# Optimization experiments

Measured on AMD Instinct MI355X. Metric: run time of the kernel, lower is better.

Reference implementation:

```python
"""Hybrid diffusion / flow-matching backbone: DEPTH layers with parallel head groups.

Each layer applies an adaLN-modulated RMSNorm, then ONE combined input projection whose
columns are split among three token mixers running side by side on the same normalised input:
  A) differential attention (6 heads, 2-D axial rotary),
  B) chunked spatial-gating MLP (gMLP style, 4 channel groups, 128-position chunks, bidirectional),
  C) multi-head latent attention (6 heads, low-rank q / kv compression, decoupled 2-D rotary key).
Head-group outputs are concatenated and sent through ONE output projection, gated residual add,
then an adaLN-modulated RMSNorm + squared-ReLU MLP, gated residual add.
Context tokens are an un-noised prefix through the same weights, modulated by c_ctx; they read
only context, latent tokens read context + latent in one softmax. Final RMSNorm on the latent stream.

Inputs: x (BATCH, SEQ, D_MODEL), c (BATCH, D_MODEL), ctx (BATCH, CTX_LEN, D_MODEL), c_ctx (D_MODEL,),
plus per-layer parameters stacked on a leading DEPTH axis.
Output: (BATCH, SEQ, D_MODEL) latent stream.
"""
import math
import jax, jax.numpy as jnp
from jax import lax
import numpy as np

D_MODEL = 2048
BATCH = 4
SEQ = 2048
DEPTH = 2

CTX_LEN = 256
GRID_W = 64
Q_BLOCK = 128
EPS = 1e-6
ROPE_THETA = 10000.0

DA_HEADS = 6
DA_QK_DIM = 64
DA_V_DIM = 2 * DA_QK_DIM
DA_WIDTH = DA_HEADS * DA_V_DIM
DA_QK_COLS = DA_HEADS * 2 * DA_QK_DIM
DA_SCALE = DA_QK_DIM ** -0.5

GM_GROUPS = 4
GM_CH = 128
GM_CHUNK = 128
GM_WIDTH = GM_GROUPS * GM_CH

MLA_HEADS = 6
MLA_Q_RANK = 512
MLA_KV_RANK = 512
MLA_NOPE = 128
MLA_ROPE = 64
MLA_V = 128
MLA_WIDTH = MLA_HEADS * MLA_V
MLA_SCALE = (MLA_NOPE + MLA_ROPE) ** -0.5

ROT_DIM = 64
MIX_WIDTH = DA_WIDTH + GM_WIDTH + MLA_WIDTH
IN_SIZES = (DA_QK_COLS, DA_QK_COLS, DA_WIDTH, GM_WIDTH, GM_WIDTH, MLA_Q_RANK, MLA_KV_RANK, MLA_ROPE)
IN_COLS = sum(IN_SIZES)
D_FF = 4 * D_MODEL


def rms_norm(x, g):
    xf = x.astype(jnp.float32)
    y = xf * lax.rsqrt(jnp.mean(xf * xf, axis=-1, keepdims=True) + EPS)
    return (y * g.astype(jnp.float32)).astype(x.dtype)


def modulate(h, shift, scale):
    return h * (1.0 + scale) + shift


def axial_rope_tables(rows):
    row = jnp.repeat(jnp.arange(rows, dtype=jnp.float32), GRID_W)
    col = jnp.tile(jnp.arange(GRID_W, dtype=jnp.float32), rows)
    n_f = ROT_DIM // 4
    inv = ROPE_THETA ** (-jnp.arange(n_f, dtype=jnp.float32) / n_f)
    ang = jnp.concatenate([row[:, None] * inv, col[:, None] * inv], axis=-1)
    return jnp.cos(ang), jnp.sin(ang)


def apply_rope(x, cos, sin):
    extra = x.ndim - 3
    cs = cos.reshape(cos.shape[:1] + (1,) * extra + cos.shape[1:]).astype(x.dtype)
    sn = sin.reshape(sin.shape[:1] + (1,) * extra + sin.shape[1:]).astype(x.dtype)
    xp = x.reshape(x.shape[:-1] + (x.shape[-1] // 2, 2))
    x0, x1 = xp[..., 0], xp[..., 1]
    return jnp.stack([x0 * cs - x1 * sn, x0 * sn + x1 * cs], axis=-1).reshape(x.shape)


def split_in(z):
    offs = [int(o) for o in np.cumsum(IN_SIZES)[:-1]]
    return jnp.split(z, offs, axis=-1)


def over_query_blocks(fn, *qs):
    b, n = qs[0].shape[:2]
    nb = n // Q_BLOCK
    blocks = tuple(jnp.moveaxis(q.reshape((b, nb, Q_BLOCK) + q.shape[2:]), 1, 0) for q in qs)
    out = lax.map(lambda blk: fn(*blk), blocks)
    out = jnp.moveaxis(out, 0, 1)
    return out.reshape((b, n) + out.shape[3:])


def diff_attention(q, k, v, lam, scale):
    s = jnp.einsum('bqhcd,bkhcd->bhcqk', q, k).astype(jnp.float32) * scale
    p = jax.nn.softmax(s, axis=-1)
    w = p[:, :, 0] - lam * p[:, :, 1]
    return jnp.einsum('bhqk,bkhd->bqhd', w.astype(v.dtype), v)


def mla_attention(q_nope, q_rope, k_nope, k_rope, v, scale):
    s = (jnp.einsum('bqhd,bkhd->bhqk', q_nope, k_nope)
         + jnp.einsum('bqhr,bkr->bhqk', q_rope, k_rope)).astype(jnp.float32) * scale
    p = jax.nn.softmax(s, axis=-1).astype(v.dtype)
    return jnp.einsum('bhqk,bkhd->bqhd', p, v)


def chunk_spatial_gating(u, v, w_spatial, b_spatial):
    b, n = u.shape[:2]
    vb = v.reshape(b, n // GM_CHUNK, GM_CHUNK, GM_GROUPS, GM_CH)
    mixed = jnp.einsum('gpq,bmqgc->bmpgc', w_spatial, vb) + b_spatial.T[None, None, :, :, None]
    return (u * mixed.reshape(b, n, GM_GROUPS, GM_CH)).reshape(b, n, GM_WIDTH)


def keys_values(z, g_mla_kv, w_mla_ukv, rope):
    b, n, _ = z.shape
    _, k, v, _, _, _, ckv, kr = split_in(z)
    k = k.reshape(b, n, DA_HEADS, 2, DA_QK_DIM)
    v = v.reshape(b, n, DA_HEADS, DA_V_DIM)
    kv = (rms_norm(ckv, g_mla_kv) @ w_mla_ukv).reshape(b, n, MLA_HEADS, MLA_NOPE + MLA_V)
    k_nope, v_mla = kv[..., :MLA_NOPE], kv[..., MLA_NOPE:]
    if rope is not None:
        cos, sin = rope
        k = apply_rope(k, cos, sin)
        kr = apply_rope(kr, cos, sin)
    return k, v, k_nope, kr, v_mla


def queries_and_gating(z, g_gm_v, w_spatial, b_spatial, g_mla_q, w_mla_uq, rope):
    b, n, _ = z.shape
    q, _, _, gu, gv, cq, _, _ = split_in(z)
    q = q.reshape(b, n, DA_HEADS, 2, DA_QK_DIM)
    qm = (rms_norm(cq, g_mla_q) @ w_mla_uq).reshape(b, n, MLA_HEADS, MLA_NOPE + MLA_ROPE)
    q_nope, q_rope = qm[..., :MLA_NOPE], qm[..., MLA_NOPE:]
    if rope is not None:
        cos, sin = rope
        q = apply_rope(q, cos, sin)
        q_rope = apply_rope(q_rope, cos, sin)
    u = jax.nn.gelu(gu, approximate=False).reshape(b, n, GM_GROUPS, GM_CH)
    v = rms_norm(jax.nn.gelu(gv, approximate=False).reshape(b, n, GM_GROUPS, GM_CH), g_gm_v)
    gated = chunk_spatial_gating(u, v, w_spatial, b_spatial)
    return q, q_nope, q_rope, gated


def diff_head_out(o, g_da_sub, lam_init):
    b, n = o.shape[:2]
    return (rms_norm(o, g_da_sub) * (1.0 - lam_init)).reshape(b, n, DA_WIDTH)


def sq_relu_mlp(h, w_fc1, w_fc2):
    return jnp.square(jax.nn.relu(h @ w_fc1)) @ w_fc2


def setup_inputs(seed: int = 0) -> dict:
    key = jax.random.key(seed)
    ks = jax.random.split(key, 25)
    f32 = jnp.float32

    def nrm(k, shape, scale):
        return jax.random.normal(k, shape, f32) * scale

    def gain(k, shape):
        return 1.0 + 0.02 * jax.random.normal(k, shape, f32)

    return {
        'x': nrm(ks[0], (BATCH, SEQ, D_MODEL), 1.0),
        'c': nrm(ks[1], (BATCH, D_MODEL), 1.0),
        'ctx': nrm(ks[2], (BATCH, CTX_LEN, D_MODEL), 1.0),
        'c_ctx': nrm(ks[3], (D_MODEL,), 1.0),
        'w_mod': nrm(ks[4], (DEPTH, D_MODEL, 6 * D_MODEL), 0.5 * D_MODEL ** -0.5),
        'b_mod': nrm(ks[5], (DEPTH, 6 * D_MODEL), 0.01),
        'g_norm_mix': gain(ks[6], (DEPTH, D_MODEL)),
        'g_norm_mlp': gain(ks[7], (DEPTH, D_MODEL)),
        'w_in': nrm(ks[8], (DEPTH, D_MODEL, IN_COLS), D_MODEL ** -0.5),
        'lam_q1': nrm(ks[9], (DEPTH, DA_QK_DIM), 0.1),
        'lam_k1': nrm(ks[10], (DEPTH, DA_QK_DIM), 0.1),
        'lam_q2': nrm(ks[11], (DEPTH, DA_QK_DIM), 0.1),
        'lam_k2': nrm(ks[12], (DEPTH, DA_QK_DIM), 0.1),
        'g_da_sub': gain(ks[13], (DEPTH, DA_V_DIM)),
        'g_gm_v': gain(ks[14], (DEPTH, GM_GROUPS, GM_CH)),
        'w_spatial': nrm(ks[15], (DEPTH, GM_GROUPS, GM_CHUNK, GM_CHUNK), GM_CHUNK ** -0.5),
        'b_spatial': gain(ks[16], (DEPTH, GM_GROUPS, GM_CHUNK)),
        'g_mla_q': gain(ks[17], (DEPTH, MLA_Q_RANK)),
        'w_mla_uq': nrm(ks[18], (DEPTH, MLA_Q_RANK, MLA_HEADS * (MLA_NOPE + MLA_ROPE)), MLA_Q_RANK ** -0.5),
        'g_mla_kv': gain(ks[19], (DEPTH, MLA_KV_RANK)),
        'w_mla_ukv': nrm(ks[20], (DEPTH, MLA_KV_RANK, MLA_HEADS * (MLA_NOPE + MLA_V)), MLA_KV_RANK ** -0.5),
        'w_out': nrm(ks[21], (DEPTH, MIX_WIDTH, D_MODEL), MIX_WIDTH ** -0.5),
        'w_fc1': nrm(ks[22], (DEPTH, D_MODEL, D_FF), D_MODEL ** -0.5),
        'w_fc2': nrm(ks[23], (DEPTH, D_FF, D_MODEL), D_FF ** -0.5),
        'g_final': gain(ks[24], (D_MODEL,)),
    }


def reference(x, c, ctx, c_ctx, w_mod, b_mod, g_norm_mix, g_norm_mlp, w_in,
              lam_q1, lam_k1, lam_q2, lam_k2, g_da_sub, g_gm_v, w_spatial, b_spatial,
              g_mla_q, w_mla_uq, g_mla_kv, w_mla_ukv, w_out, w_fc1, w_fc2, g_final):
    n = x.shape[1]
    rows = n // GRID_W
    rope = axial_rope_tables(rows)
    xc = ctx
    sc_lat = jax.nn.silu(c)
    sc_ctx = jax.nn.silu(c_ctx)

    for l in range(DEPTH):
        update_ctx = l < DEPTH - 1
        lam_init = 0.8 - 0.6 * math.exp(-0.3 * l)
        f32 = jnp.float32
        lam = (jnp.exp(jnp.sum(lam_q1[l].astype(f32) * lam_k1[l].astype(f32)))
               - jnp.exp(jnp.sum(lam_q2[l].astype(f32) * lam_k2[l].astype(f32))) + lam_init)

        mod = sc_lat @ w_mod[l] + b_mod[l]
        mod_c = sc_ctx @ w_mod[l] + b_mod[l]
        sh1, sc1, gt1, sh2, sc2, gt2 = jnp.split(mod[:, None, :], 6, axis=-1)
        csh1, csc1, cgt1, csh2, csc2, cgt2 = jnp.split(mod_c, 6, axis=-1)

        h = modulate(rms_norm(x, g_norm_mix[l]), sh1, sc1)
        hc = modulate(rms_norm(xc, g_norm_mix[l]), csh1, csc1)
        z = h @ w_in[l]
        zc = hc @ w_in[l]

        k, v, kn, kr, vm = keys_values(z, g_mla_kv[l], w_mla_ukv[l], rope)
        kc, vc, knc, krc, vmc = keys_values(zc, g_mla_kv[l], w_mla_ukv[l], None)
        q, qn, qr, gated = queries_and_gating(z, g_gm_v[l], w_spatial[l], b_spatial[l],
                                              g_mla_q[l], w_mla_uq[l], rope)

        k_all = jnp.concatenate([kc, k], axis=1)
        v_all = jnp.concatenate([vc, v], axis=1)
        kn_all = jnp.concatenate([knc, kn], axis=1)
        kr_all = jnp.concatenate([krc, kr], axis=1)
        vm_all = jnp.concatenate([vmc, vm], axis=1)
        o_da = over_query_blocks(lambda qb: diff_attention(qb, k_all, v_all, lam, DA_SCALE), q)
        o_mla = over_query_blocks(
            lambda qnb, qrb: mla_attention(qnb, qrb, kn_all, kr_all, vm_all, MLA_SCALE), qn, qr)
        heads = jnp.concatenate([diff_head_out(o_da, g_da_sub[l], lam_init), gated,
                                 o_mla.reshape(o_mla.shape[0], n, MLA_WIDTH)], axis=-1)
        x = x + gt1 * (heads @ w_out[l])

        h2 = modulate(rms_norm(x, g_norm_mlp[l]), sh2, sc2)
        x = x + gt2 * sq_relu_mlp(h2, w_fc1[l], w_fc2[l])

        if update_ctx:
            qc, qnc, qrc, gated_c = queries_and_gating(zc, g_gm_v[l], w_spatial[l], b_spatial[l],
                                                       g_mla_q[l], w_mla_uq[l], None)
            o_da_c = diff_attention(qc, kc, vc, lam, DA_SCALE)
            o_mla_c = mla_attention(qnc, qrc, knc, krc, vmc, MLA_SCALE)
            heads_c = jnp.concatenate([diff_head_out(o_da_c, g_da_sub[l], lam_init), gated_c,
                                       o_mla_c.reshape(o_mla_c.shape[0], CTX_LEN, MLA_WIDTH)], axis=-1)
            xc = xc + cgt1 * (heads_c @ w_out[l])
            h2c = modulate(rms_norm(xc, g_norm_mlp[l]), csh2, csc2)
            xc = xc + cgt2 * sq_relu_mlp(h2c, w_fc1[l], w_fc2[l])

    return rms_norm(x, g_final)
```

## Files before the change

### kernel.hip

```cpp
#include <hip/hip_runtime.h>
#include <hip/hip_cooperative_groups.h>
#include <cstdio>
#include <cstdint>
namespace cg = cooperative_groups;
namespace pg8 {
#define PG8_LAS __attribute__((address_space(3)))
typedef unsigned short bf16_t;
typedef short bf16x8 __attribute__((ext_vector_type(8)));
typedef float f32x4 __attribute__((ext_vector_type(4)));
typedef unsigned u32x4 __attribute__((ext_vector_type(4)));
constexpr int BM = 256, BK = 64, HALF = 128, HTB = HALF * BK * 2  , STAGE_BYTES = 8 * HTB, NXCD = 8, WGM = 8;

__host__ __device__ __forceinline__ int lds_byte(int r, int c) { const int st = (r >> 4) * 2 + (c >> 5), rr = r & 15, cc = c & 31, ob = rr * 64 + cc * 2; return st * 1024 + (ob ^ (((ob >> 9) & 1) << 5)); }
__host__ __device__ __forceinline__ void stage_rc(int b, int& R, int& C) { const int st = b / 1024, sb = b % 1024, swz = sb ^ (((sb >> 9) & 1) << 5); R = (st >> 1) * 16 + swz / 64; C = (st & 1) * 32 + (swz % 64) / 2; }
__host__ __device__ __forceinline__ int perm32(int rho) { const int n = rho >> 4, i = rho & 15; return 8 * (i >> 2) + 4 * n + (i & 3); }

struct Unit { int pm, pn, k0, ks; };
struct Gemm { const bf16_t* A; const bf16_t* Bt; int M, N, K, ld; };

__device__ __forceinline__ unsigned cvt_pk_bf16(float lo, float hi) { unsigned r; asm volatile("v_cvt_pk_bf16_f32 %0, %1, %2" : "=v"(r) : "v"(lo), "v"(hi)); return r; }
typedef float f32x2 __attribute__((ext_vector_type(2)));
__device__ __forceinline__ f32x2 gelu_pk(f32x2 v) {
    const f32x2 av = __builtin_elementwise_abs(v), d = av * 0.2316418882f + 1.0f;
    f32x2 t; t.x = __builtin_amdgcn_rcpf(d.x); t.y = __builtin_amdgcn_rcpf(d.y);
// ... 235 lines not shown
    asm volatile("s_waitcnt lgkmcnt(0)" ::: "memory");
    const float* W = inp<I_WMOD>() + ((size_t)l * DM + kc * 64) * MODW + nc * 256 + lane * 4;
    f32x4 acc[5];
#pragma unroll
    for (int bb = 0; bb < 5; ++bb) acc[bb] = (f32x4){0.f, 0.f, 0.f, 0.f};
#pragma unroll 8
    for (int kk = 0; kk < 64; ++kk) { const f32x4 w = *(const f32x4*)(W + (size_t)kk * MODW);
#pragma unroll
        for (int bb = 0; bb < 5; ++bb) acc[bb] += w * scr[bb * 64 + kk]; }
    float* P = WSP(float, WS_MODP) + ((size_t)(l * 32 + kc) * 5) * MODW + nc * 256 + lane * 4;
#pragma unroll
    for (int bb = 0; bb < 5; ++bb) *(f32x4*)(P + (size_t)bb * MODW) = acc[bb];
    asm volatile("s_waitcnt lgkmcnt(0)" ::: "memory");
}

__device__ __forceinline__ void p0_prologue(const Args& A, const Frame& F) {
    int tid_ = threadIdx.x; asm volatile("" : "+v"(tid_)); const int ptid = tid_, plane = ptid & 63, pwave = __builtin_amdgcn_readfirstlane(ptid >> 6);
    LAS float* scr = (LAS float*)(F.lds + pwave * 16384);
    const int gw = F.vcu * NWAVES + pwave, NGW = F.G * NWAVES;
    constexpr int I_MOD = DEPTH * 32 * 48;
    constexpr int T_IN = (DM / 64) * (NZ / 32), T_OUT = (DM / 64) * (DM / 32), T_FC1 = (DM / 64) * (FF / 32), T_FC2 = (FF / 64) * (DM / 32), T_UQ = (RANK / 64) * (NUQ / 32), T_UKV = (RANK / 64) * (NUKV / 32);
    constexpr int T_L = T_IN + T_OUT + T_FC1 + T_FC2 + T_UQ + T_UKV;
    constexpr int NITEMS = I_MOD + DEPTH * T_L;
    for (int it = gw; it < NITEMS; it += NGW) {
        if (it < I_MOD) { p0_mod_item(A, F, scr, it, plane); continue; }
        int r = it - I_MOD; const int l = r / T_L; r -= l * T_L;
        if (r < T_IN)  { p0_transpose_item(inp<I_WIN>() + (size_t)l * DM * NZ, DM, NZ, WSP(bf16, WS_WIN) + (size_t)l * NZP * DM, nullptr, scr, r, plane); continue; } r -= T_IN;
        if (r < T_OUT) { p0_transpose_item(inp<I_WOUT>() + (size_t)l * DM * DM, DM, DM, WSP(bf16, WS_WOUT) + (size_t)l * DM * DM, nullptr, scr, r, plane); continue; } r -= T_OUT;
        if (r < T_FC1) { p0_transpose_item(inp<I_WFC1>() + (size_t)l * DM * FF, DM, FF, WSP(bf16, WS_WFC1) + (size_t)l * FF * DM, nullptr, scr, r, plane); continue; } r -= T_FC1;
        if (r < T_FC2) { p0_transpose_item(inp<I_WFC2>() + (size_t)l * FF * DM, FF, DM, WSP(bf16, WS_WFC2) + (size_t)l * DM * FF, nullptr, scr, r, plane); continue; } r -= T_FC2;
        if (r < T_UQ)  { p0_transpose_item(inp<I_WUQ>() + (size_t)l * RANK * NUQ, RANK, NUQ, WSP(bf16, WS_WUQ) + (size_t)l * NUQP * RANK, inp<I_GMQ>() + l * RANK, scr, r, plane); continue; } r -= T_UQ;
        p0_transpose_item(inp<I_WUKV>() + (size_t)l * RANK * NUKV, RANK, NUKV, WSP(bf16, WS_WUKV) + (size_t)l * NUKV * RANK, inp<I_GMKV>() + l * RANK, scr, r, plane);
    }
    const int gt = F.vcu * NTHR + ptid, NGT = F.G * NTHR;
    for (int i = gt; i < DEPTH * (NZP - NZ) * DM / 8; i += NGT) { const int l = i / ((NZP - NZ) * DM / 8), r = i % ((NZP - NZ) * DM / 8);
        *(u32x4*)(WSP(bf16, WS_WIN) + ((size_t)l * NZP + NZ) * DM + (size_t)r * 8) = (u32x4){0u, 0u, 0u, 0u}; }
    for (int i = gt; i < DEPTH * (NUQP - NUQ) * RANK / 8; i += NGT) { const int l = i / ((NUQP - NUQ) * RANK / 8), r = i % ((NUQP - NUQ) * RANK / 8);
        *(u32x4*)(WSP(bf16, WS_WUQ) + ((size_t)l * NUQP + NUQ) * RANK + (size_t)r * 8) = (u32x4){0u, 0u, 0u, 0u}; }
    for (int i = gt; i < DEPTH * 4 * 128 * 128 / 8; i += NGT) { const f32x4 a = *(const f32x4*)(inp<I_WSP>() + (size_t)i * 8), b = *(const f32x4*)(inp<I_WSP>() + (size_t)i * 8 + 4);
        *(u32x4*)(WSP(bf16, WS_WSP) + (size_t)i * 8) = pack8(a, b); }
    if (gt < 64 * 16) { const int pos = gt >> 4, f = gt & 15; const float inv = powf(10000.0f, -(float)f / 16.0f); const float ang = (float)pos * inv;
        WSP(float, WS_ROPE)[gt] = cosf(ang); WSP(float, WS_ROPE)[1024 + gt] = sinf(ang); }
    if (gt < 64 * DEPTH) {
        const int l = gt >> 6; const float a = inp<I_LQ1>()[l * 64 + plane] * inp<I_LK1>()[l * 64 + plane], b = inp<I_LQ2>()[l * 64 + plane] * inp<I_LK2>()[l * 64 + plane];
        const float sa = wave_sum(a), sb = wave_sum(b); const float lam_init = 0.8f - 0.6f * expf(-0.3f * (float)l);
        if (plane == 0) WSP(float, WS_SCAL)[l] = expf(sa) - expf(sb) + lam_init;
    }
}
// ... 69 lines not shown
    __device__ __forceinline__ void done(const pg8::Unit&) const {}
};

__device__ __forceinline__ void rope8(f32x4& v0, f32x4& v1, const float* ropetab, int pos, int f0) {
    const f32x4 c = *(const f32x4*)(ropetab + pos * 16 + f0), s = *(const f32x4*)(ropetab + 1024 + pos * 16 + f0);
    const f32x4 a = v0, b = v1;
    v0[0] = a[0] * c[0] - a[1] * s[0]; v0[1] = a[0] * s[0] + a[1] * c[0]; v0[2] = a[2] * c[1] - a[3] * s[1]; v0[3] = a[2] * s[1] + a[3] * c[1];
    v1[0] = b[0] * c[2] - b[1] * s[2]; v1[1] = b[0] * s[2] + b[1] * c[2]; v1[2] = b[2] * c[3] - b[3] * s[3]; v1[3] = b[2] * s[3] + b[3] * c[3];
}
__device__ __forceinline__ f32x4 gelu4(f32x4 v) { const f32x2 a = pg8::gelu_pk((f32x2){v[0], v[1]}), b = pg8::gelu_pk((f32x2){v[2], v[3]}); return (f32x4){a.x, a.y, b.x, b.y}; }
__device__ __forceinline__ float ss8(f32x4 a, f32x4 b) { return (a[0] * a[0] + a[1] * a[1]) + (a[2] * a[2] + a[3] * a[3]) + (b[0] * b[0] + b[1] * b[1]) + (b[2] * b[2] + b[3] * b[3]); }

struct EpiZ {
    static constexpr bool PERM = true, AFTER_DRAIN = false;
    unsigned char* ws; const float* ropetab;
    __device__ __forceinline__ void operator()(const f32x4 (&acc)[2][2][4][2], const pg8::Unit& u, int wr, int wc, int fr, int fq) const {
        const int pn = u.pn;
#pragma unroll
        for (int ai = 0; ai < 2; ++ai)
#pragma unroll
            for (int m = 0; m < 4; ++m) {
                const int row = u.pm * 256 + ai * 128 + wr * 64 + m * 16 + fr;
                const int b = row / TOK, rr = row - b * TOK; const bool lat = rr >= CTX; const int t = rr - CTX, prow = (t >> 6) & 31, pcol = t & 63;
                float ssq = 0.f;
#pragma unroll
                for (int bj = 0; bj < 2; ++bj) {
                    const int colt = bj * 128 + wc * 32 + 8 * fq;
                    f32x4 v0 = acc[ai][bj][m][0], v1 = acc[ai][bj][m][1];
                    if (pn < 6) {
                        if (lat) { const int j0 = (colt & 63) >> 1; rope8(v0, v1, ropetab, j0 < 16 ? prow : pcol, j0 & 15); }
                        if (pn < 3) { v0 *= DA_QS; v1 *= DA_QS; *(u32x4*)((bf16*)(ws + WS_QDA) + (size_t)row * 768 + pn * 256 + colt) = pack8(v0, v1); }
// ... 20 lines not shown
                        }
                    }
                }
                if (pn >= 13 && pn < 17) {
                    ssq += __shfl_xor(ssq, 16); ssq += __shfl_xor(ssq, 32);
                    if (fq == 0) { if (pn < 15) ((float*)(ws + WS_CQSS))[(size_t)row * 8 + (pn - 13) * 4 + wc] = ssq; else ((float*)(ws + WS_CKVSS))[(size_t)row * 8 + (pn - 15) * 4 + wc] = ssq; }
                }
            }
    }
};
__device__ __forceinline__ float rstd8(const float* p, float inv_n) { const f32x4 a = *(const f32x4*)p, b = *(const f32x4*)(p + 4); return 1.0f / sqrtf(((a[0] + a[1]) + (a[2] + a[3]) + (b[0] + b[1]) + (b[2] + b[3])) * inv_n + EPS); }

struct EpiKV {
    static constexpr bool PERM = true, AFTER_DRAIN = false;
    unsigned char* ws;
    __device__ __forceinline__ void operator()(const f32x4 (&acc)[2][2][4][2], const pg8::Unit& u, int wr, int wc, int fr, int fq) const {
#pragma unroll
        for (int ai = 0; ai < 2; ++ai)
#pragma unroll
            for (int m = 0; m < 4; ++m) {
                const int row = u.pm * 256 + ai * 128 + wr * 64 + m * 16 + fr;
                const float rs = rstd8((const float*)(ws + WS_CKVSS) + (size_t)row * 8, 1.f / RANK);
                const int c = wc * 32 + 8 * fq;
                *(u32x4*)((bf16*)(ws + WS_KMLA) + (size_t)row * 1152 + u.pn * 192 + c) = pack8(acc[ai][0][m][0] * rs, acc[ai][0][m][1] * rs);
                *(u32x4*)((bf16*)(ws + WS_VMLA) + (size_t)row * 768 + u.pn * 128 + c) = pack8(acc[ai][1][m][0] * rs, acc[ai][1][m][1] * rs);
            }
    }
};
struct EpiQ {
    static constexpr bool PERM = true, AFTER_DRAIN = false;
    unsigned char* ws; const float* ropetab;
    __device__ __forceinline__ void operator()(const f32x4 (&acc)[2][2][4][2], const pg8::Unit& u, int wr, int wc, int fr, int fq) const {
#pragma unroll
        for (int ai = 0; ai < 2; ++ai)
#pragma unroll
            for (int m = 0; m < 4; ++m) {
                const int row = u.pm * 256 + ai * 128 + wr * 64 + m * 16 + fr;
                const int b = row / TOK, rr = row - b * TOK; const bool lat = rr >= CTX; const int t = rr - CTX, prow = (t >> 6) & 31, pcol = t & 63;
                const float rs = rstd8((const float*)(ws + WS_CQSS) + (size_t)row * 8, 1.f / RANK) * MLA_QS;
#pragma unroll
                for (int bj = 0; bj < 2; ++bj) {
                    const int col = u.pn * 256 + bj * 128 + wc * 32 + 8 * fq;
                    if (col < NUQ) {
                        f32x4 v0 = acc[ai][bj][m][0] * rs, v1 = acc[ai][bj][m][1] * rs;
                        const int hd = col / 192, i = col - hd * 192;
                        if (lat && i >= 128) { const int j0 = (i - 128) >> 1; rope8(v0, v1, ropetab, j0 < 16 ? prow : pcol, j0 & 15); }
                        *(u32x4*)((bf16*)(ws + WS_QMLA) + (size_t)row * 1152 + col) = pack8(v0, v1);
                    }
                }
            }
    }
};
struct EpiResid {
    static constexpr bool PERM = true, AFTER_DRAIN = false;
    unsigned char* ws; const float* xin; const float* cin; const float* gate; bool from_inputs;
    __device__ __forceinline__ void operator()(const f32x4 (&acc)[2][2][4][2], const pg8::Unit& u, int wr, int wc, int fr, int fq) const {
        const int b = u.pm / 9; const bool isctx = (u.pm - b * 9) == 0; const int bsel = isctx ? 4 : b;
        const float* gp = gate + (size_t)bsel * MODW + u.pn * 256 + wc * 32 + 8 * fq;
        f32x4 g[2][2];
#pragma unroll
        for (int bj = 0; bj < 2; ++bj) { g[bj][0] = *(const f32x4*)(gp + bj * 128); g[bj][1] = *(const f32x4*)(gp + bj * 128 + 4); }
#pragma unroll
        for (int ai = 0; ai < 2; ++ai)
#pragma unroll
            for (int m = 0; m < 4; ++m) {
                const int row = u.pm * 256 + ai * 128 + wr * 64 + m * 16 + fr; const int rr = row - b * TOK;
                const float* bp = from_inputs ? (isctx ? cin + (size_t)(b * CTX + rr) * DM : xin + (size_t)(b * SEQ + rr - CTX) * DM) : (const float*)(ws + WS_XW) + (size_t)row * DM;
                float* op = (float*)(ws + WS_XW) + (size_t)row * DM;
#pragma unroll
                for (int bj = 0; bj < 2; ++bj) { const int c = u.pn * 256 + bj * 128 + wc * 32 + 8 * fq;
                    const f32x4 b0 = *(const f32x4*)(bp + c), b1 = *(const f32x4*)(bp + c + 4);
                    *(f32x4*)(op + c) = b0 + g[bj][0] * acc[ai][bj][m][0]; *(f32x4*)(op + c + 4) = b1 + g[bj][1] * acc[ai][bj][m][1]; }
            }
    }
};
struct EpiSlab {
    static constexpr bool PERM = true, AFTER_DRAIN = false;
    float* slab; const float* gate;
    __device__ __forceinline__ void operator()(const f32x4 (&acc)[2][2][4][2], const pg8::Unit& u, int wr, int wc, int fr, int fq) const {
        const int b = u.pm / 9; const float* gp = gate + u.pn * 256 + wc * 32 + 8 * fq;
        f32x4 g[2][2];
#pragma unroll
        for (int bj = 0; bj < 2; ++bj) { g[bj][0] = *(const f32x4*)(gp + bj * 128); g[bj][1] = *(const f32x4*)(gp + bj * 128 + 4); }
#pragma unroll
        for (int ai = 0; ai < 2; ++ai)
#pragma unroll
            for (int m = 0; m < 4; ++m) {
                const int crow_ = b * CTX + ai * 128 + wr * 64 + m * 16 + fr;
                float* op = slab + ((size_t)u.ks * 1024 + crow_) * DM + u.pn * 256 + wc * 32 + 8 * fq;
#pragma unroll
                for (int bj = 0; bj < 2; ++bj) { *(f32x4*)(op + bj * 128) = g[bj][0] * acc[ai][bj][m][0]; *(f32x4*)(op + bj * 128 + 4) = g[bj][1] * acc[ai][bj][m][1]; }
            }
    }
};
struct EpiFc1 {
    static constexpr bool PERM = true, AFTER_DRAIN = false;
    unsigned char* ws;
    __device__ __forceinline__ void operator()(const f32x4 (&acc)[2][2][4][2], const pg8::Unit& u, int wr, int wc, int fr, int fq) const {
#pragma unroll
        for (int ai = 0; ai < 2; ++ai)
#pragma unroll
            for (int m = 0; m < 4; ++m) {
                const int row = u.pm * 256 + ai * 128 + wr * 64 + m * 16 + fr;
#pragma unroll
                for (int bj = 0; bj < 2; ++bj) { const int c = u.pn * 256 + bj * 128 + wc * 32 + 8 * fq;
                    f32x4 v0 = __builtin_elementwise_max(acc[ai][bj][m][0], (f32x4){0.f, 0.f, 0.f, 0.f}), v1 = __builtin_elementwise_max(acc[ai][bj][m][1], (f32x4){0.f, 0.f, 0.f, 0.f});
                    *(u32x4*)((bf16*)(ws + WS_ACT) + (size_t)row * FF + c) = pack8(v0 * v0, v1 * v1); }
            }
    }
};
#define XB_TMO      128
#define XB_XCNT(j)  (256  + 64 * (j))
#define XB_XSUB(j)  (1280 + 64 * (j))
// ... 53 lines not shown
            __builtin_amdgcn_fence(__ATOMIC_ACQUIRE, "agent");
            xb_add(&bar[XB_XGEN(b.x)], 1u);
            asm volatile("s_waitcnt vmcnt(0)" ::: "memory");
        } else {
            XB_SPIN(xb_ld(&bar[XB_XGEN(b.x)]) == gen, bar);
            __builtin_amdgcn_fence(__ATOMIC_ACQUIRE, "agent");
            asm volatile("s_waitcnt vmcnt(0)" ::: "memory");
        }
    }
    __syncthreads();
}

namespace att {
#define SBAR() __builtin_amdgcn_sched_barrier(0)
constexpr int V_TILE = 64 * 128 * 2, K_OFF = 2 * V_TILE, K_TILE_MAX = 64 * 192 * 2, WS_OFF = K_OFF + 2 * K_TILE_MAX;
constexpr float THR = 6.0f;
__device__ __forceinline__ int crow(int r, int hi) { return (r & 3) + 8 * (r >> 2) + 4 * hi; }
__device__ __forceinline__ int v_st(int k, int c) { const int kk = (k & ~0xC) | ((k & 4) << 1) | ((k & 8) >> 1); return ((kk >> 3) * 4 + (c >> 5)) * 512 + ((kk & 7) * 32 + (c & 31)) * 2; }
__device__ __forceinline__ int v_rd_base(int lane) { return ((lane & 3) << 3) | (((lane >> 2) & 3) << 6) | (((lane >> 4) & 1) << 5) | (((lane >> 5) & 1) << 8); }
constexpr int v_rd_off(int d0, int ks, int half) { return d0 * 512 + ks * 4096 + half * 2048; }
template <int OFF> __device__ __forceinline__ s16x4 tr_read(int vb) { s16x4 r; asm volatile("ds_read_b64_tr_b16 %0, %1 offset:%2" : "=&v"(r) : "v"(vb), "i"(OFF) : "memory"); return r; }
template <int D0> __device__ __forceinline__ void pv_one(f32x16& od, int vb, bf16x8 pa0, bf16x8 pa1, bf16x8 pa2, bf16x8 pa3) {
    const s16x4 l0 = tr_read<v_rd_off(D0, 0, 0)>(vb), h0 = tr_read<v_rd_off(D0, 0, 1)>(vb), l1 = tr_read<v_rd_off(D0, 1, 0)>(vb), h1 = tr_read<v_rd_off(D0, 1, 1)>(vb);
    const s16x4 l2 = tr_read<v_rd_off(D0, 2, 0)>(vb), h2 = tr_read<v_rd_off(D0, 2, 1)>(vb), l3 = tr_read<v_rd_off(D0, 3, 0)>(vb), h3 = tr_read<v_rd_off(D0, 3, 1)>(vb);
    asm volatile("s_waitcnt lgkmcnt(0)" ::: "memory"); SBAR();
#define PK(L, H) (bf16x8){L[0], L[1], L[2], L[3], H[0], H[1], H[2], H[3]}
    od = __builtin_amdgcn_mfma_f32_32x32x16_bf16(pa0, PK(l0, h0), od, 0, 0, 0);
    od = __builtin_amdgcn_mfma_f32_32x32x16_bf16(pa1, PK(l1, h1), od, 0, 0, 0);
    od = __builtin_amdgcn_mfma_f32_32x32x16_bf16(pa2, PK(l2, h2), od, 0, 0, 0);
    od = __builtin_amdgcn_mfma_f32_32x32x16_bf16(pa3, PK(l3, h3), od, 0, 0, 0);
// ... 18 lines not shown
    v_read8<2>(vb, LA, HA);
    asm volatile("s_waitcnt lgkmcnt(8)" ::: "memory"); SBAR(); pv_mma4(o, pa1, LB, HB); SBAR();
    v_read8<3>(vb, LB, HB);
    asm volatile("s_waitcnt lgkmcnt(8)" ::: "memory"); SBAR(); pv_mma4(o, pa2, LA, HA); SBAR();
    asm volatile("s_waitcnt lgkmcnt(0)" ::: "memory"); SBAR(); pv_mma4(o, pa3, LB, HB);
}
#undef PKV
template <int DQK> __device__ __forceinline__ int k_off(int r, int c) { return r * (DQK * 2) + ((c ^ ((r >> 1) & 7)) << 4); }

template <int DQK>
__device__ __forceinline__ void attn_pass(f32x16 (&o)[4], const bf16* __restrict__ Qw, int ldq, const bf16* __restrict__ Kb, int ldk, const bf16* __restrict__ Vb, int ldv, int NT, LAS unsigned char* lds) {
    constexpr int KT = 64 * DQK * 2, NKC = DQK / 8, NKS = (64 * NKC) / NTHR, ND = DQK / 16;
    int tid_ = threadIdx.x; asm volatile("" : "+v"(tid_)); const int tid = tid_, wid = tid >> 6, lane = tid & 63, r32 = lane & 31, hi = lane >> 5;
    LAS unsigned char* V_lds = lds; LAS unsigned char* K_lds = lds + K_OFF;
    LAS float* wsf = (LAS float*)(lds + WS_OFF) + wid * 64;
    bf16x8 qr[ND];
#pragma unroll
    for (int d0 = 0; d0 < ND; ++d0) qr[d0] = *(const bf16x8*)(Qw + (size_t)r32 * ldq + d0 * 16 + hi * 8);
    unsigned kgo[NKS]; int klo[NKS];
#pragma unroll
    for (int i = 0; i < NKS; ++i) { const int idx = tid + NTHR * i, r = idx / NKC, c = idx - r * NKC; kgo[i] = (unsigned)(r * ldk + c * 8) * 2u; klo[i] = k_off<DQK>(r, c); }
    const int sr = tid >> 4, sc = (tid & 15) * 8, vst0 = v_st(sr, sc), vst1 = v_st(32 + sr, sc);
    const unsigned vgo0 = (unsigned)(sr * ldv + sc) * 2u, vgo1 = (unsigned)((32 + sr) * ldv + sc) * 2u;
    const int vb0 = (int)(uintptr_t)V_lds + v_rd_base(lane);
    bf16x8 ksA[NKS], vsA0, vsA1, ksB[NKS], vsB0, vsB1;
#define SLOAD(S, k0) do { const char* kt_ = (const char*)(Kb + (size_t)(k0) * ldk); const char* vt_ = (const char*)(Vb + (size_t)(k0) * ldv); \
        _Pragma("unroll") for (int i_ = 0; i_ < NKS; ++i_) ks##S[i_] = *(const bf16x8*)(kt_ + kgo[i_]); \
        vs##S##0 = *(const bf16x8*)(vt_ + vgo0); vs##S##1 = *(const bf16x8*)(vt_ + vgo1); } while (0)
#define SWRITE(S, buf) do { _Pragma("unroll") for (int i_ = 0; i_ < NKS; ++i_) *(LAS bf16x8*)(K_lds + (buf) * KT + klo[i_]) = ks##S[i_]; \
        *(LAS bf16x8*)(V_lds + (buf) * V_TILE + vst0) = vs##S##0; *(LAS bf16x8*)(V_lds + (buf) * V_TILE + vst1) = vs##S##1; } while (0)
    float m_reg = -1e30f, l_reg = 0.f;
#pragma unroll
    for (int d = 0; d < 4; ++d) o[d] = f32x16{};
#define TILE(buf) do { \
        f32x16 p0 = f32x16{}, p1 = f32x16{}; \
        { const LAS unsigned char* Kt = K_lds + (buf) * KT; \
          _Pragma("unroll") for (int d0 = 0; d0 < ND; ++d0) { \
              const bf16x8 b0 = *(const LAS bf16x8*)(Kt + k_off<DQK>(r32, 2 * d0 + hi)), b1 = *(const LAS bf16x8*)(Kt + k_off<DQK>(32 + r32, 2 * d0 + hi)); \
              p0 = __builtin_amdgcn_mfma_f32_32x32x16_bf16(b0, qr[d0], p0, 0, 0, 0); \
              p1 = __builtin_amdgcn_mfma_f32_32x32x16_bf16(b1, qr[d0], p1, 0, 0, 0); } } \
        float pmax = p0[0]; \
        _Pragma("unroll") for (int r = 1; r < 16; ++r) pmax = fmaxf(pmax, p0[r]); \
        _Pragma("unroll") for (int r = 0; r < 16; ++r) pmax = fmaxf(pmax, p1[r]); \
        { auto rr = __builtin_amdgcn_permlane32_swap(__float_as_uint(pmax), __float_as_uint(pmax), false, false); pmax = fmaxf(__uint_as_float(rr[0]), __uint_as_float(rr[1])); } \
        float alpha = 1.f; \
        if (!__all(pmax - m_reg <= THR)) { const float mn = fmaxf(m_reg, pmax); alpha = __builtin_amdgcn_exp2f(m_reg - mn); m_reg = mn; \
            if (hi == 0) wsf[r32] = alpha; asm volatile("s_waitcnt lgkmcnt(0)" ::: "memory"); \
            _Pragma("unroll") for (int r = 0; r < 16; ++r) { const float a = wsf[crow(r, hi)]; \
                _Pragma("unroll") for (int d = 0; d < 4; ++d) o[d][r] *= a; } \
            asm volatile("s_waitcnt lgkmcnt(0)" ::: "memory"); } \
        float ps = 0.f; \
        _Pragma("unroll") for (int r = 0; r < 16; ++r) { p0[r] = __builtin_amdgcn_exp2f(p0[r] - m_reg); p1[r] = __builtin_amdgcn_exp2f(p1[r] - m_reg); ps += p0[r] + p1[r]; } \
        { auto rr = __builtin_amdgcn_permlane32_swap(__float_as_uint(ps), __float_as_uint(ps), false, false); ps = __uint_as_float(rr[0]) + __uint_as_float(rr[1]); } \
        l_reg = l_reg * alpha + ps; \
        bf16x8 pa0, pa1, pa2, pa3; \
// ... 193 lines not shown
            pg8::Gemm g{WSP(bf16, WS_HN), WSP(bf16, WS_WIN) + (size_t)l * NZP * DM, M, NZP, DM, DM}; TileOrder S; S.init(NZP, F.G, (int)blockIdx.x, 0);
            EpiZ E{F.ws, ropetab};
            pg8::gemm_phase<EpiZ, TileOrder, true, true>(F.lds, g, S, E);
        } } SEAM(pb + 1);
        for (int rep_ = 0; rep_ < NREP(4); ++rep_) { if (rep_) xcd_barrier(xb); if (PHM(4) && IN(pb + 2)) {
            const bool split = F.G >= 200; const int naux = split ? F.G - 192 : F.G, caux = split ? F.vcu - 192 : F.vcu;
            if (split && F.vcu < 192) { att::da_latent(A, F, l, F.vcu); }
            else {
                { pg8::Gemm g{WSP(bf16, WS_CKV), WSP(bf16, WS_WUKV) + (size_t)l * NUKV * RANK, M, NUKV, RANK, RANK}; TileOrder S; S.init(NUKV, naux, caux, 0);
                  EpiKV E{F.ws}; pg8::gemm_phase<EpiKV, TileOrder, true, true>(F.lds, g, S, E); }
                { pg8::Gemm g{WSP(bf16, WS_CQ), WSP(bf16, WS_WUQ) + (size_t)l * NUQP * RANK, M, NUQP, RANK, RANK}; TileOrder S; S.init(NUQP, naux, caux, last ? 1 : 0);
                  EpiQ E{F.ws, ropetab}; pg8::gemm_phase<EpiQ, TileOrder, true, true>(F.lds, g, S, E); }
                for (int un = caux; un < 72 * 4; un += naux) { const int ch = un >> 2, g = un & 3; if (last && (ch % 18) < 2) continue; att::gate_unit(A, F, l, ch, g); }
                if (!last) for (int un = caux; un < 24; un += naux) att::da_ctx(A, F, l, un);
                if (!split) for (int un = caux; un < 192; un += naux) att::da_latent(A, F, l, un);
            }
        } } SEAM(pb + 2);
        for (int rep_ = 0; rep_ < NREP(5); ++rep_) { if (rep_) xcd_barrier(xb); if (PHM(5) && IN(pb + 3)) { att::mla_phase(A, F, !last); } } SEAM(pb + 3);
        for (int rep_ = 0; rep_ < NREP(6); ++rep_) { if (rep_) xcd_barrier(xb); if (PHM(6) && IN(pb + 4)) {
            { pg8::Gemm g{WSP(bf16, WS_HEADS), WSP(bf16, WS_WOUT) + (size_t)l * DM * DM, M, DM, DM, DM}; TileOrder S; S.init(DM, F.G, (int)blockIdx.x, 1);
              EpiResid E{F.ws, inp<I_X>(), inp<I_CTX>(), modl + 2 * DM, first};
              pg8::gemm_phase<EpiResid, TileOrder, true, true>(F.lds, g, S, E); }
            if (!last) {
              pg8::Gemm g{WSP(bf16, WS_HEADS), WSP(bf16, WS_WOUT) + (size_t)l * DM * DM, M, DM, DM / 8, DM}; TileOrder S; S.init(DM, F.G, (int)blockIdx.x, 3, 8, DM / 8);
              EpiSlab E{WSP(float, WS_SLAB), modl + 4 * MODW + 2 * DM};
              pg8::gemm_phase<EpiSlab, TileOrder, true, true>(F.lds, g, S, E); }
        } } SEAM(pb + 4);
        for (int rep_ = 0; rep_ < NREP(7); ++rep_) { if (rep_) xcd_barrier(xb); if (PHM(7) && IN(pb + 5)) { norm_phase(A, F, l, first ? 2 : 0, inp<I_GMLP>() + l * DM, 3 * DM, last ? nullptr : WSP(float, WS_SLAB), last); } } SEAM(pb + 5);
        for (int rep_ = 0; rep_ < NREP(8); ++rep_) { if (rep_) xcd_barrier(xb); if (PHM(8) && IN(pb + 6)) {
            pg8::Gemm g{WSP(bf16, WS_HN), WSP(bf16, WS_WFC1) + (size_t)l * FF * DM, M, FF, DM, DM}; TileOrder S; S.init(FF, F.G, (int)blockIdx.x, last ? 1 : 0);
            EpiFc1 E{F.ws};
            pg8::gemm_phase<EpiFc1, TileOrder, true, true>(F.lds, g, S, E);
        } } SEAM(pb + 6);
        for (int rep_ = 0; rep_ < NREP(9); ++rep_) { if (rep_) xcd_barrier(xb); if (PHM(9) && IN(pb + 7)) {
            { pg8::Gemm g{WSP(bf16, WS_ACT), WSP(bf16, WS_WFC2) + (size_t)l * DM * FF, M, DM, FF, FF}; TileOrder S; S.init(DM, F.G, (int)blockIdx.x, 1);
              EpiResid E{F.ws, inp<I_X>(), inp<I_CTX>(), modl + 5 * DM, false};
              pg8::gemm_phase<EpiResid, TileOrder, true, true>(F.lds, g, S, E); }
            if (!last) {
              pg8::Gemm g{WSP(bf16, WS_ACT), WSP(bf16, WS_WFC2) + (size_t)l * DM * FF, M, DM, FF / 8, FF}; TileOrder S; S.init(DM, F.G, (int)blockIdx.x, 3, 8, FF / 8);
              EpiSlab E{WSP(float, WS_SLAB), modl + 4 * MODW + 5 * DM};
              pg8::gemm_phase<EpiSlab, TileOrder, true, true>(F.lds, g, S, E); }
        } } SEAM(pb + 7);
    }
    for (int rep_ = 0; rep_ < NREP(10); ++rep_) { if (rep_) xcd_barrier(xb); if (PHM(10) && IN(PH_FINAL)) { final_norm_phase(A, F); } }
#undef IN
#undef SEAM
}
// ... 30 lines not shown
```

Measured before the change: 2.448 ms.

## Defer weight transposes into idle slots of later phases and trim epilogue addressing

The prologue no longer converts and transposes every layer's weights up front. It converts only the layer-0 input, uq and ukv weights there. The remaining conversions move into phases with idle CUs: w_out runs after the gating and attention aux work, fc1 and fc2 after MLA on the spare CUs, and fc2 plus the next layer's input weights on the CUs left idle by the FC1 tile tail. This aims to hide the conversion cost behind underused phases. The change also parks extra Q fragments in LDS to cut register pressure, and makes the GEMM epilogues advance pointers incrementally instead of recomputing addresses. It adds ordering risk, since each deferred weight must be finished before the GEMM that reads it.

```diff
diff --git a/kernel.hip b/kernel.hip
--- a/kernel.hip
+++ b/kernel.hip
@@ -273,24 +273,35 @@
     asm volatile("s_waitcnt lgkmcnt(0)" ::: "memory");
 }
 
+enum { J_IN = 1, J_OUT = 2, J_FC1 = 4, J_FC2 = 8, J_UQ = 16, J_UKV = 32 };
+__device__ __forceinline__ void conv_weights(const Args& A, const Frame& F, int l, int jobs, int wcu, int ncu, int shift = 0) {
+    int tid_ = threadIdx.x; asm volatile("" : "+v"(tid_)); const int ptid = tid_, plane = ptid & 63, pwave = __builtin_amdgcn_readfirstlane(ptid >> 6);
+    LAS float* scr = (LAS float*)(F.lds + pwave * 16384);
+    const int NGW = ncu * NWAVES, gw = (wcu * NWAVES + pwave + NGW - (shift % NGW)) % NGW;
+    constexpr int T_IN = (DM / 64) * (NZ / 32), T_OUT = (DM / 64) * (DM / 32), T_FC1 = (DM / 64) * (FF / 32), T_FC2 = (FF / 64) * (DM / 32), T_UQ = (RANK / 64) * (NUQ / 32), T_UKV = (RANK / 64) * (NUKV / 32);
+    const int n_in = (jobs & J_IN) ? T_IN : 0, n_out = (jobs & J_OUT) ? T_OUT : 0, n_fc1 = (jobs & J_FC1) ? T_FC1 : 0, n_fc2 = (jobs & J_FC2) ? T_FC2 : 0, n_uq = (jobs & J_UQ) ? T_UQ : 0, n_ukv = (jobs & J_UKV) ? T_UKV : 0;
+    const int total = n_in + n_out + n_fc1 + n_fc2 + n_uq + n_ukv;
+    for (int it = gw; it < total; it += NGW) {
+        int r = it;
+        if (r < n_in)  { p0_transpose_item(inp<I_WIN>() + (size_t)l * DM * NZ, DM, NZ, WSP(bf16, WS_WIN) + (size_t)l * NZP * DM, nullptr, scr, r, plane); continue; } r -= n_in;
+        if (r < n_out) { p0_transpose_item(inp<I_WOUT>() + (size_t)l * DM * DM, DM, DM, WSP(bf16, WS_WOUT) + (size_t)l * DM * DM, nullptr, scr, r, plane); continue; } r -= n_out;
+        if (r < n_fc1) { p0_transpose_item(inp<I_WFC1>() + (size_t)l * DM * FF, DM, FF, WSP(bf16, WS_WFC1) + (size_t)l * FF * DM, nullptr, scr, r, plane); continue; } r -= n_fc1;
+        if (r < n_fc2) { p0_transpose_item(inp<I_WFC2>() + (size_t)l * FF * DM, FF, DM, WSP(bf16, WS_WFC2) + (size_t)l * DM * FF, nullptr, scr, r, plane); continue; } r -= n_fc2;
+        if (r < n_uq)  { p0_transpose_item(inp<I_WUQ>() + (size_t)l * RANK * NUQ, RANK, NUQ, WSP(bf16, WS_WUQ) + (size_t)l * NUQP * RANK, inp<I_GMQ>() + l * RANK, scr, r, plane); continue; } r -= n_uq;
+        p0_transpose_item(inp<I_WUKV>() + (size_t)l * RANK * NUKV, RANK, NUKV, WSP(bf16, WS_WUKV) + (size_t)l * NUKV * RANK, inp<I_GMKV>() + l * RANK, scr, r, plane);
+    }
+}
+#ifndef DEFER_CONV
+#define DEFER_CONV 1
+#endif
 __device__ __forceinline__ void p0_prologue(const Args& A, const Frame& F) {
     int tid_ = threadIdx.x; asm volatile("" : "+v"(tid_)); const int ptid = tid_, plane = ptid & 63, pwave = __builtin_amdgcn_readfirstlane(ptid >> 6);
     LAS float* scr = (LAS float*)(F.lds + pwave * 16384);
     const int gw = F.vcu * NWAVES + pwave, NGW = F.G * NWAVES;
     constexpr int I_MOD = DEPTH * 32 * 48;
-    constexpr int T_IN = (DM / 64) * (NZ / 32), T_OUT = (DM / 64) * (DM / 32), T_FC1 = (DM / 64) * (FF / 32), T_FC2 = (FF / 64) * (DM / 32), T_UQ = (RANK / 64) * (NUQ / 32), T_UKV = (RANK / 64) * (NUKV / 32);
-    constexpr int T_L = T_IN + T_OUT + T_FC1 + T_FC2 + T_UQ + T_UKV;
-    constexpr int NITEMS = I_MOD + DEPTH * T_L;
-    for (int it = gw; it < NITEMS; it += NGW) {
-        if (it < I_MOD) { p0_mod_item(A, F, scr, it, plane); continue; }
-        int r = it - I_MOD; const int l = r / T_L; r -= l * T_L;
-        if (r < T_IN)  { p0_transpose_item(inp<I_WIN>() + (size_t)l * DM * NZ, DM, NZ, WSP(bf16, WS_WIN) + (size_t)l * NZP * DM, nullptr, scr, r, plane); continue; } r -= T_IN;
-        if (r < T_OUT) { p0_transpose_item(inp<I_WOUT>() + (size_t)l * DM * DM, DM, DM, WSP(bf16, WS_WOUT) + (size_t)l * DM * DM, nullptr, scr, r, plane); continue; } r -= T_OUT;
-        if (r < T_FC1) { p0_transpose_item(inp<I_WFC1>() + (size_t)l * DM * FF, DM, FF, WSP(bf16, WS_WFC1) + (size_t)l * FF * DM, nullptr, scr, r, plane); continue; } r -= T_FC1;
-        if (r < T_FC2) { p0_transpose_item(inp<I_WFC2>() + (size_t)l * FF * DM, FF, DM, WSP(bf16, WS_WFC2) + (size_t)l * DM * FF, nullptr, scr, r, plane); continue; } r -= T_FC2;
-        if (r < T_UQ)  { p0_transpose_item(inp<I_WUQ>() + (size_t)l * RANK * NUQ, RANK, NUQ, WSP(bf16, WS_WUQ) + (size_t)l * NUQP * RANK, inp<I_GMQ>() + l * RANK, scr, r, plane); continue; } r -= T_UQ;
-        p0_transpose_item(inp<I_WUKV>() + (size_t)l * RANK * NUKV, RANK, NUKV, WSP(bf16, WS_WUKV) + (size_t)l * NUKV * RANK, inp<I_GMKV>() + l * RANK, scr, r, plane);
-    }
+    for (int it = gw; it < I_MOD; it += NGW) p0_mod_item(A, F, scr, it, plane);
+    if (DEFER_CONV) conv_weights(A, F, 0, J_IN | J_UQ | J_UKV, F.vcu, F.G, I_MOD);
+    else for (int l = 0; l < DEPTH; ++l) conv_weights(A, F, l, J_IN | J_OUT | J_FC1 | J_FC2 | J_UQ | J_UKV, F.vcu, F.G, I_MOD);
     const int gt = F.vcu * NTHR + ptid, NGT = F.G * NTHR;
     for (int i = gt; i < DEPTH * (NZP - NZ) * DM / 8; i += NGT) { const int l = i / ((NZP - NZ) * DM / 8), r = i % ((NZP - NZ) * DM / 8);
         *(u32x4*)(WSP(bf16, WS_WIN) + ((size_t)l * NZP + NZ) * DM + (size_t)r * 8) = (u32x4){0u, 0u, 0u, 0u}; }
@@ -390,7 +401,8 @@
 struct EpiZ {
     static constexpr bool PERM = true, AFTER_DRAIN = false;
     unsigned char* ws; const float* ropetab;
-    __device__ __forceinline__ void operator()(const f32x4 (&acc)[2][2][4][2], const pg8::Unit& u, int wr, int wc, int fr, int fq) const {
+    __device__ __forceinline__ void operator()(const f32x4 (&acc)[2][2][4][2], const pg8::Unit& u, int wr, int wc, int fr_, int fq_) const {
+        int fr = fr_, fq = fq_; asm volatile("" : "+v"(fr), "+v"(fq));
         const int pn = u.pn;
 #pragma unroll
         for (int ai = 0; ai < 2; ++ai)
@@ -441,7 +453,8 @@
 struct EpiKV {
     static constexpr bool PERM = true, AFTER_DRAIN = false;
     unsigned char* ws;
-    __device__ __forceinline__ void operator()(const f32x4 (&acc)[2][2][4][2], const pg8::Unit& u, int wr, int wc, int fr, int fq) const {
+    __device__ __forceinline__ void operator()(const f32x4 (&acc)[2][2][4][2], const pg8::Unit& u, int wr, int wc, int fr_, int fq_) const {
+        int fr = fr_, fq = fq_; asm volatile("" : "+v"(fr), "+v"(fq));
 #pragma unroll
         for (int ai = 0; ai < 2; ++ai)
 #pragma unroll
@@ -457,7 +470,8 @@
 struct EpiQ {
     static constexpr bool PERM = true, AFTER_DRAIN = false;
     unsigned char* ws; const float* ropetab;
-    __device__ __forceinline__ void operator()(const f32x4 (&acc)[2][2][4][2], const pg8::Unit& u, int wr, int wc, int fr, int fq) const {
+    __device__ __forceinline__ void operator()(const f32x4 (&acc)[2][2][4][2], const pg8::Unit& u, int wr, int wc, int fr_, int fq_) const {
+        int fr = fr_, fq = fq_; asm volatile("" : "+v"(fr), "+v"(fq));
 #pragma unroll
         for (int ai = 0; ai < 2; ++ai)
 #pragma unroll
@@ -481,9 +495,14 @@
 struct EpiResid {
     static constexpr bool PERM = true, AFTER_DRAIN = false;
     unsigned char* ws; const float* xin; const float* cin; const float* gate; bool from_inputs;
-    __device__ __forceinline__ void operator()(const f32x4 (&acc)[2][2][4][2], const pg8::Unit& u, int wr, int wc, int fr, int fq) const {
+    __device__ __forceinline__ void operator()(const f32x4 (&acc)[2][2][4][2], const pg8::Unit& u, int wr, int wc, int fr_, int fq_) const {
+        int fr = fr_, fq = fq_; asm volatile("" : "+v"(fr), "+v"(fq));
         const int b = u.pm / 9; const bool isctx = (u.pm - b * 9) == 0; const int bsel = isctx ? 4 : b;
-        const float* gp = gate + (size_t)bsel * MODW + u.pn * 256 + wc * 32 + 8 * fq;
+        const int c0 = u.pn * 256 + wc * 32 + 8 * fq;
+        const float* gp = gate + (size_t)bsel * MODW + c0;
+        const int row0 = u.pm * 256 + wr * 64 + fr, rr0 = row0 - b * TOK;
+        const float* bp = (from_inputs ? (isctx ? cin + (size_t)(b * CTX + rr0) * DM : xin + (size_t)(b * SEQ + rr0 - CTX) * DM) : (const float*)(ws + WS_XW) + (size_t)row0 * DM) + c0;
+        float* op = (float*)(ws + WS_XW) + (size_t)row0 * DM + c0;
         f32x4 g[2][2];
 #pragma unroll
         for (int bj = 0; bj < 2; ++bj) { g[bj][0] = *(const f32x4*)(gp + bj * 128); g[bj][1] = *(const f32x4*)(gp + bj * 128 + 4); }
@@ -491,21 +510,21 @@
         for (int ai = 0; ai < 2; ++ai)
 #pragma unroll
             for (int m = 0; m < 4; ++m) {
-                const int row = u.pm * 256 + ai * 128 + wr * 64 + m * 16 + fr; const int rr = row - b * TOK;
-                const float* bp = from_inputs ? (isctx ? cin + (size_t)(b * CTX + rr) * DM : xin + (size_t)(b * SEQ + rr - CTX) * DM) : (const float*)(ws + WS_XW) + (size_t)row * DM;
-                float* op = (float*)(ws + WS_XW) + (size_t)row * DM;
-#pragma unroll
-                for (int bj = 0; bj < 2; ++bj) { const int c = u.pn * 256 + bj * 128 + wc * 32 + 8 * fq;
-                    const f32x4 b0 = *(const f32x4*)(bp + c), b1 = *(const f32x4*)(bp + c + 4);
-                    *(f32x4*)(op + c) = b0 + g[bj][0] * acc[ai][bj][m][0]; *(f32x4*)(op + c + 4) = b1 + g[bj][1] * acc[ai][bj][m][1]; }
+#pragma unroll
+                for (int bj = 0; bj < 2; ++bj) {
+                    const f32x4 b0 = *(const f32x4*)(bp + bj * 128), b1 = *(const f32x4*)(bp + bj * 128 + 4);
+                    *(f32x4*)(op + bj * 128) = b0 + g[bj][0] * acc[ai][bj][m][0]; *(f32x4*)(op + bj * 128 + 4) = b1 + g[bj][1] * acc[ai][bj][m][1]; }
+                const int adv = (m == 3 ? 80 : 16) * DM; bp += adv; op += adv; asm volatile("" : "+v"(bp), "+v"(op));
             }
     }
 };
 struct EpiSlab {
     static constexpr bool PERM = true, AFTER_DRAIN = false;
     float* slab; const float* gate;
-    __device__ __forceinline__ void operator()(const f32x4 (&acc)[2][2][4][2], const pg8::Unit& u, int wr, int wc, int fr, int fq) const {
-        const int b = u.pm / 9; const float* gp = gate + u.pn * 256 + wc * 32 + 8 * fq;
+    __device__ __forceinline__ void operator()(const f32x4 (&acc)[2][2][4][2], const pg8::Unit& u, int wr, int wc, int fr_, int fq_) const {
+        int fr = fr_, fq = fq_; asm volatile("" : "+v"(fr), "+v"(fq));
+        const int b = u.pm / 9; const int c0 = u.pn * 256 + wc * 32 + 8 * fq; const float* gp = gate + c0;
+        float* op = slab + ((size_t)u.ks * 1024 + b * CTX + wr * 64 + fr) * DM + c0;
         f32x4 g[2][2];
 #pragma unroll
         for (int bj = 0; bj < 2; ++bj) { g[bj][0] = *(const f32x4*)(gp + bj * 128); g[bj][1] = *(const f32x4*)(gp + bj * 128 + 4); }
@@ -513,17 +532,17 @@
         for (int ai = 0; ai < 2; ++ai)
 #pragma unroll
             for (int m = 0; m < 4; ++m) {
-                const int crow_ = b * CTX + ai * 128 + wr * 64 + m * 16 + fr;
-                float* op = slab + ((size_t)u.ks * 1024 + crow_) * DM + u.pn * 256 + wc * 32 + 8 * fq;
 #pragma unroll
                 for (int bj = 0; bj < 2; ++bj) { *(f32x4*)(op + bj * 128) = g[bj][0] * acc[ai][bj][m][0]; *(f32x4*)(op + bj * 128 + 4) = g[bj][1] * acc[ai][bj][m][1]; }
+                op += (m == 3 ? 80 : 16) * DM; asm volatile("" : "+v"(op));
             }
     }
 };
 struct EpiFc1 {
     static constexpr bool PERM = true, AFTER_DRAIN = false;
     unsigned char* ws;
-    __device__ __forceinline__ void operator()(const f32x4 (&acc)[2][2][4][2], const pg8::Unit& u, int wr, int wc, int fr, int fq) const {
+    __device__ __forceinline__ void operator()(const f32x4 (&acc)[2][2][4][2], const pg8::Unit& u, int wr, int wc, int fr_, int fq_) const {
+        int fr = fr_, fq = fq_; asm volatile("" : "+v"(fr), "+v"(fq));
 #pragma unroll
         for (int ai = 0; ai < 2; ++ai)
 #pragma unroll
@@ -607,6 +626,7 @@
 namespace att {
 #define SBAR() __builtin_amdgcn_sched_barrier(0)
 constexpr int V_TILE = 64 * 128 * 2, K_OFF = 2 * V_TILE, K_TILE_MAX = 64 * 192 * 2, WS_OFF = K_OFF + 2 * K_TILE_MAX;
+constexpr int QR_OFF = WS_OFF + 2048;
 constexpr float THR = 6.0f;
 __device__ __forceinline__ int crow(int r, int hi) { return (r & 3) + 8 * (r >> 2) + 4 * hi; }
 __device__ __forceinline__ int v_st(int k, int c) { const int kk = (k & ~0xC) | ((k & 4) << 1) | ((k & 8) >> 1); return ((kk >> 3) * 4 + (c >> 5)) * 512 + ((kk & 7) * 32 + (c & 31)) * 2; }
@@ -655,9 +675,13 @@
     int tid_ = threadIdx.x; asm volatile("" : "+v"(tid_)); const int tid = tid_, wid = tid >> 6, lane = tid & 63, r32 = lane & 31, hi = lane >> 5;
     LAS unsigned char* V_lds = lds; LAS unsigned char* K_lds = lds + K_OFF;
     LAS float* wsf = (LAS float*)(lds + WS_OFF) + wid * 64;
-    bf16x8 qr[ND];
-#pragma unroll
-    for (int d0 = 0; d0 < ND; ++d0) qr[d0] = *(const bf16x8*)(Qw + (size_t)r32 * ldq + d0 * 16 + hi * 8);
+    constexpr int NDR = ND < 8 ? ND : 8;
+    bf16x8 qr[NDR];
+#pragma unroll
+    for (int d0 = 0; d0 < NDR; ++d0) qr[d0] = *(const bf16x8*)(Qw + (size_t)r32 * ldq + d0 * 16 + hi * 8);
+    LAS unsigned char* qpark = lds + QR_OFF + wid * 4096 + lane * 16;
+#pragma unroll
+    for (int d0 = NDR; d0 < ND; ++d0) *(LAS bf16x8*)(qpark + (d0 - NDR) * 1024) = *(const bf16x8*)(Qw + (size_t)r32 * ldq + d0 * 16 + hi * 8);
     unsigned kgo[NKS]; int klo[NKS];
 #pragma unroll
     for (int i = 0; i < NKS; ++i) { const int idx = tid + NTHR * i, r = idx / NKC, c = idx - r * NKC; kgo[i] = (unsigned)(r * ldk + c * 8) * 2u; klo[i] = k_off<DQK>(r, c); }
@@ -678,8 +702,9 @@
         { const LAS unsigned char* Kt = K_lds + (buf) * KT; \
           _Pragma("unroll") for (int d0 = 0; d0 < ND; ++d0) { \
               const bf16x8 b0 = *(const LAS bf16x8*)(Kt + k_off<DQK>(r32, 2 * d0 + hi)), b1 = *(const LAS bf16x8*)(Kt + k_off<DQK>(32 + r32, 2 * d0 + hi)); \
-              p0 = __builtin_amdgcn_mfma_f32_32x32x16_bf16(b0, qr[d0], p0, 0, 0, 0); \
-              p1 = __builtin_amdgcn_mfma_f32_32x32x16_bf16(b1, qr[d0], p1, 0, 0, 0); } } \
+              bf16x8 qf; if (d0 < NDR) qf = qr[d0 < NDR ? d0 : 0]; else qf = *(const LAS bf16x8*)(qpark + (d0 - NDR) * 1024); \
+              p0 = __builtin_amdgcn_mfma_f32_32x32x16_bf16(b0, qf, p0, 0, 0, 0); \
+              p1 = __builtin_amdgcn_mfma_f32_32x32x16_bf16(b1, qf, p1, 0, 0, 0); } } \
         float pmax = p0[0]; \
         _Pragma("unroll") for (int r = 1; r < 16; ++r) pmax = fmaxf(pmax, p0[r]); \
         _Pragma("unroll") for (int r = 0; r < 16; ++r) pmax = fmaxf(pmax, p1[r]); \
@@ -903,9 +928,13 @@
                 for (int un = caux; un < 72 * 4; un += naux) { const int ch = un >> 2, g = un & 3; if (last && (ch % 18) < 2) continue; att::gate_unit(A, F, l, ch, g); }
                 if (!last) for (int un = caux; un < 24; un += naux) att::da_ctx(A, F, l, un);
                 if (!split) for (int un = caux; un < 192; un += naux) att::da_latent(A, F, l, un);
+                if (DEFER_CONV) { __syncthreads(); conv_weights(A, F, l, J_OUT, caux, naux); __syncthreads(); }
             }
         } } SEAM(pb + 2);
-        for (int rep_ = 0; rep_ < NREP(5); ++rep_) { if (rep_) xcd_barrier(xb); if (PHM(5) && IN(pb + 3)) { att::mla_phase(A, F, !last); } } SEAM(pb + 3);
+        for (int rep_ = 0; rep_ < NREP(5); ++rep_) { if (rep_) xcd_barrier(xb); if (PHM(5) && IN(pb + 3)) { att::mla_phase(A, F, !last);
+            if (DEFER_CONV && F.G >= 200 && F.vcu >= 192) { __syncthreads(); conv_weights(A, F, l, last ? (J_FC1 | J_FC2) : J_FC1, F.vcu - 192, F.G - 192); __syncthreads(); }
+            else if (DEFER_CONV && F.G < 200) { __syncthreads(); conv_weights(A, F, l, last ? (J_FC1 | J_FC2) : J_FC1, F.vcu, F.G); __syncthreads(); }
+        } } SEAM(pb + 3);
         for (int rep_ = 0; rep_ < NREP(6); ++rep_) { if (rep_) xcd_barrier(xb); if (PHM(6) && IN(pb + 4)) {
             { pg8::Gemm g{WSP(bf16, WS_HEADS), WSP(bf16, WS_WOUT) + (size_t)l * DM * DM, M, DM, DM, DM}; TileOrder S; S.init(DM, F.G, (int)blockIdx.x, 1);
               EpiResid E{F.ws, inp<I_X>(), inp<I_CTX>(), modl + 2 * DM, first};
@@ -920,6 +949,10 @@
             pg8::Gemm g{WSP(bf16, WS_HN), WSP(bf16, WS_WFC1) + (size_t)l * FF * DM, M, FF, DM, DM}; TileOrder S; S.init(FF, F.G, (int)blockIdx.x, last ? 1 : 0);
             EpiFc1 E{F.ws};
             pg8::gemm_phase<EpiFc1, TileOrder, true, true>(F.lds, g, S, E);
+            if (DEFER_CONV && !last) {
+                const int nun = 36 * (FF / 256), rem = nun % F.G, nidle = rem ? F.G - rem : F.G, cid = rem ? (int)blockIdx.x - rem : (int)blockIdx.x;
+                if (cid >= 0) { __syncthreads(); conv_weights(A, F, l, J_FC2, cid, nidle); conv_weights(A, F, l + 1, J_IN | J_UQ | J_UKV, cid, nidle); __syncthreads(); }
+            }
         } } SEAM(pb + 6);
         for (int rep_ = 0; rep_ < NREP(9); ++rep_) { if (rep_) xcd_barrier(xb); if (PHM(9) && IN(pb + 7)) {
             { pg8::Gemm g{WSP(bf16, WS_ACT), WSP(bf16, WS_WFC2) + (size_t)l * DM * FF, M, DM, FF, FF}; TileOrder S; S.init(DM, F.G, (int)blockIdx.x, 1);
```

Result: faster. 2.390 ms (-2.4%).
